# Optimization experiments

Hardware: AMD Instinct MI355X
Metric: run time of the kernel (lower is better)

The kernel has to match this reference:

```python
import math
import jax, jax.numpy as jnp
from jax import lax

D_MODEL = 1024
BATCH = 32
SEQ = 256
DEPTH = 2
DEC_BATCH = 8
DEC_SEQ = 1024
PAST_LEN = 256

GRID_W = 64
HEAD_DIM = 64
N_Q_HEADS = 8
N_KV_HEADS = 2
Q_PER_KV = N_Q_HEADS // N_KV_HEADS
ATTN_WIDTH = N_Q_HEADS * HEAD_DIM
KV_WIDTH = N_KV_HEADS * HEAD_DIM
FOURIER_WIDTH = D_MODEL // 4
FOURIER_GROUPS = 4
FOURIER_GROUP_DIM = FOURIER_WIDTH // FOURIER_GROUPS
HYENA_WIDTH = D_MODEL // 4
HYENA_ORDER = 2
HYENA_PROJ = (HYENA_ORDER + 1) * HYENA_WIDTH
SHORT_CONV = 3
HYENA_EMB_DIM = 33
HYENA_BANDS = (HYENA_EMB_DIM - 1) // 2
HYENA_FILTER_WIDTH = 64
HYENA_MIN_DECAY = 3.07
HYENA_MAX_DECAY = 15.35
MIX_WIDTH = FOURIER_WIDTH + HYENA_WIDTH + ATTN_WIDTH
IN_WIDTH = FOURIER_WIDTH + HYENA_PROJ + ATTN_WIDTH + 2 * KV_WIDTH
WINDOW = 128
BLOCK = 128
ROPE_BASE = 10000.0
D_FF = 2816
N_SUB = 3
RMS_EPS = 1e-6


F32 = jnp.float32


def rmsnorm(x, g):
    xf = x.astype(F32)
    y = xf * lax.rsqrt(jnp.mean(xf * xf, axis=-1, keepdims=True) + RMS_EPS)
    return (y * g.astype(F32)).astype(x.dtype)


def modulation(cvec, w, b):
    m = jax.nn.silu(cvec) @ w + b
    return m.reshape(m.shape[0], 1, N_SUB, 3, D_MODEL)


def swiglu(h, wg, wu, wd):
    return (jax.nn.silu(h @ wg) * (h @ wu)) @ wd


def fourier_mix(u):
    b, n, _ = u.shape
    uf = u.astype(F32).reshape(b, n, FOURIER_GROUPS, FOURIER_GROUP_DIM)
    y = jnp.fft.fft2(uf, axes=(1, 3), norm='ortho').real
    return y.reshape(b, n, FOURIER_WIDTH).astype(u.dtype)


def short_conv(x, w):
    n = x.shape[1]
    pad = SHORT_CONV // 2
    xp = jnp.pad(x, ((0, 0), (pad, pad), (0, 0)))
    return sum(xp[:, i:i + n] * w[i] for i in range(SHORT_CONV))


def hyena_filters(n, w1, b1, w2, b2, w3, freq, decay):
    d = jnp.arange(n, dtype=F32)
    t = jnp.linspace(0.0, 1.0, n, dtype=F32)[:, None]
    f = jnp.linspace(1e-4, HYENA_BANDS - 1, HYENA_BANDS, dtype=F32)
    ang = (2.0 * math.pi / n) * d[:, None] * f[None, :]
    feats = jnp.concatenate([t, jnp.cos(ang), -jnp.sin(ang)], axis=-1)
    fr = freq.astype(F32)
    h = jnp.sin(fr * (feats @ w1.astype(F32) + b1.astype(F32)))
    h = jnp.sin(fr * (h @ w2.astype(F32) + b2.astype(F32)))
    h = (h @ w3.astype(F32)).reshape(n, 2, HYENA_ORDER, HYENA_WIDTH)
    window = jnp.exp(-t[:, :, None] * jnp.abs(decay.astype(F32))[None])
    h = h * window[:, None]
    fwd, bwd = h[:, 0], h[:, 1]
    return jnp.concatenate([fwd, jnp.zeros_like(fwd[:1]), bwd[:0:-1]], axis=0)


def fft_long_conv(u, k, bias):
    n = u.shape[1]
    uf = jnp.fft.rfft(u.astype(F32), n=2 * n, axis=1)
    kf = jnp.fft.rfft(k, n=2 * n, axis=0)
    y = jnp.fft.irfft(uf * kf[None], n=2 * n, axis=1)[:, :n] / (2 * n)
    return (y + u.astype(F32) * bias.astype(F32)).astype(u.dtype)


def hyena_mix(u, conv_w, w1, b1, w2, b2, w3, freq, decay, bias):
    z = short_conv(u, conv_w)
    v, g1, g2 = jnp.split(z, HYENA_ORDER + 1, axis=-1)
    k = hyena_filters(u.shape[1], w1, b1, w2, b2, w3, freq, decay)
    z = g1 * fft_long_conv(v, k[:, 0], bias[0])
    return g2 * fft_long_conv(z, k[:, 1], bias[1])


def rope_half(x, ang):
    c = jnp.cos(ang)[None, :, None, :]
    s = jnp.sin(ang)[None, :, None, :]
    x1, x2 = jnp.split(x.astype(F32), 2, axis=-1)
    return jnp.concatenate([x1 * c - x2 * s, x2 * c + x1 * s], axis=-1)


def axial_rope(x):
    n = x.shape[1]
    rows = n // GRID_W
    row = jnp.repeat(jnp.arange(rows, dtype=F32), GRID_W)
    col = jnp.tile(jnp.arange(GRID_W, dtype=F32), rows)
    half = HEAD_DIM // 2
    inv = ROPE_BASE ** (-jnp.arange(0, half, 2, dtype=F32) / half)
    xr, xc = jnp.split(x, 2, axis=-1)
    out = jnp.concatenate([rope_half(xr, row[:, None] * inv[None]),
                           rope_half(xc, col[:, None] * inv[None])], axis=-1)
    return out.astype(x.dtype)


def latent_attention(q, k, v, ck, cv, sink):
    b, n = q.shape[:2]
    nb = n // BLOCK
    c_len = ck.shape[1]
    scale = HEAD_DIM ** -0.5
    qb = q.reshape(b, nb, BLOCK, N_KV_HEADS, Q_PER_KV, HEAD_DIM)
    pad = ((0, 0), (BLOCK, BLOCK), (0, 0), (0, 0))
    kb = jnp.pad(k, pad).reshape(b, nb + 2, BLOCK, N_KV_HEADS, HEAD_DIM)
    vb = jnp.pad(v, pad).reshape(b, nb + 2, BLOCK, N_KV_HEADS, HEAD_DIM)
    band = lambda t: jnp.concatenate([t[:, :-2], t[:, 1:-1], t[:, 2:]], axis=2)
    kband, vband = band(kb), band(vb)
    qi = jnp.arange(BLOCK)
    kj = jnp.arange(3 * BLOCK)
    blk = jnp.arange(nb)
    rel = kj[None, :] - BLOCK - qi[:, None]
    kpos = (blk[:, None] - 1) * BLOCK + kj[None, :]
    valid = (jnp.abs(rel) <= WINDOW)[None] & ((kpos >= 0) & (kpos < n))[:, None, :]
    s_loc = jnp.einsum('bnqhgd,bnshd->bnhgqs', qb, kband, preferred_element_type=F32) * scale
    s_loc = jnp.where(valid[None, :, None, None], s_loc, -jnp.inf)
    s_ctx = jnp.einsum('bnqhgd,bchd->bnhgqc', qb, ck, preferred_element_type=F32) * scale
    s_sink = jnp.broadcast_to(sink.astype(F32).reshape(N_KV_HEADS, Q_PER_KV)[None, None, :, :, None, None],
                              s_loc.shape[:-1] + (1,))
    p = jax.nn.softmax(jnp.concatenate([s_loc, s_ctx, s_sink], axis=-1), axis=-1)
    s_w = 3 * BLOCK
    o = (jnp.einsum('bnhgqs,bnshd->bnqhgd', p[..., :s_w].astype(v.dtype), vband)
         + jnp.einsum('bnhgqc,bchd->bnqhgd', p[..., s_w:s_w + c_len].astype(cv.dtype), cv))
    return o.reshape(b, n, ATTN_WIDTH)


def context_attention(q, k, v, sink):
    b, c_len = q.shape[:2]
    nq = c_len // BLOCK
    scale = HEAD_DIM ** -0.5
    qb = q.reshape(b, nq, BLOCK, N_KV_HEADS, Q_PER_KV, HEAD_DIM).transpose(1, 0, 2, 3, 4, 5)
    sink_col = sink.astype(F32).reshape(N_KV_HEADS, Q_PER_KV)

    def one_block(qblk):
        s = jnp.einsum('bqhgd,bchd->bhgqc', qblk, k, preferred_element_type=F32) * scale
        s_sink = jnp.broadcast_to(sink_col[None, :, :, None, None], s.shape[:-1] + (1,))
        p = jax.nn.softmax(jnp.concatenate([s, s_sink], axis=-1), axis=-1)[..., :c_len]
        return jnp.einsum('bhgqc,bchd->bqhgd', p.astype(v.dtype), v)

    o = lax.map(one_block, qb)
    return o.transpose(1, 0, 2, 3, 4, 5).reshape(b, c_len, ATTN_WIDTH)


def trunk_layer(x, m, latent, ctx_k, ctx_v, g, wg, wu, wd, w_in, w_out, conv_w,
                f_w1, f_b1, f_w2, f_b2, f_w3, f_freq, decay, hbias, sink):
    b, n, _ = x.shape
    h = rmsnorm(x, g[0]) * (1 + m[:, :, 0, 1]) + m[:, :, 0, 0]
    x = x + 0.5 * m[:, :, 0, 2] * rmsnorm(swiglu(h, wg[0], wu[0], wd[0]), g[1])
    h = rmsnorm(x, g[2]) * (1 + m[:, :, 1, 1]) + m[:, :, 1, 0]
    p = h @ w_in
    o1 = FOURIER_WIDTH
    o2 = o1 + HYENA_PROJ
    o3 = o2 + ATTN_WIDTH
    o4 = o3 + KV_WIDTH
    y_f = fourier_mix(p[..., :o1])
    y_h = hyena_mix(p[..., o1:o2], conv_w, f_w1, f_b1, f_w2, f_b2, f_w3, f_freq, decay, hbias)
    q = p[..., o2:o3].reshape(b, n, N_Q_HEADS, HEAD_DIM)
    k = p[..., o3:o4].reshape(b, n, N_KV_HEADS, HEAD_DIM)
    v = p[..., o4:].reshape(b, n, N_KV_HEADS, HEAD_DIM)
    if latent:
        y_a = latent_attention(axial_rope(q), axial_rope(k), v, ctx_k, ctx_v, sink)
    else:
        y_a = context_attention(q, k, v, sink)
    y = jnp.concatenate([y_f, y_h, y_a], axis=-1) @ w_out
    x = x + m[:, :, 1, 2] * rmsnorm(y, g[3])
    h = rmsnorm(x, g[4]) * (1 + m[:, :, 2, 1]) + m[:, :, 2, 0]
    x = x + 0.5 * m[:, :, 2, 2] * rmsnorm(swiglu(h, wg[1], wu[1], wd[1]), g[5])
    return x, k, v


def setup_inputs(seed: int = 0) -> dict:
    key = jax.random.key(seed)
    ks = jax.random.split(key, 24)
    nrm = lambda k, shape, s: jax.random.normal(k, shape, F32) * s
    kv_cache_shape = (DEC_BATCH, DEPTH, PAST_LEN, N_KV_HEADS, HEAD_DIM)
    return {
        'x_prompt': nrm(ks[0], (BATCH, SEQ, D_MODEL), 1.0),
        'x_sample': nrm(ks[1], (DEC_BATCH, DEC_SEQ, D_MODEL), 1.0),
        'cache_k': nrm(ks[2], kv_cache_shape, 1.0),
        'cache_v': nrm(ks[3], kv_cache_shape, 1.0),
        'c': nrm(ks[4], (DEC_BATCH, D_MODEL), 1.0),
        'c_ctx': nrm(ks[5], (D_MODEL,), 1.0),
        'w_mod': nrm(ks[6], (DEPTH, D_MODEL, 3 * N_SUB * D_MODEL), 0.5 * D_MODEL ** -0.5),
        'b_mod': nrm(ks[7], (DEPTH, 3 * N_SUB * D_MODEL), 0.02),
        'norm_g': 1.0 + nrm(ks[8], (DEPTH, 2 * N_SUB, D_MODEL), 0.05),
        'ffn_w_gate': nrm(ks[9], (DEPTH, 2, D_MODEL, D_FF), D_MODEL ** -0.5),
        'ffn_w_up': nrm(ks[10], (DEPTH, 2, D_MODEL, D_FF), D_MODEL ** -0.5),
        'ffn_w_down': nrm(ks[11], (DEPTH, 2, D_FF, D_MODEL), D_FF ** -0.5),
        'w_in': nrm(ks[12], (DEPTH, D_MODEL, IN_WIDTH), D_MODEL ** -0.5),
        'w_out': nrm(ks[13], (DEPTH, MIX_WIDTH, D_MODEL), MIX_WIDTH ** -0.5),
        'hyena_conv_w': nrm(ks[14], (DEPTH, SHORT_CONV, HYENA_PROJ), SHORT_CONV ** -0.5),
        'hyena_f_w1': nrm(ks[15], (DEPTH, HYENA_EMB_DIM, HYENA_FILTER_WIDTH), HYENA_EMB_DIM ** -0.5),
# ... rest of the reference not shown
```

## Files before the change

### kernel.hip

```cpp
#include <hip/hip_runtime.h>
#include <hip/hip_cooperative_groups.h>
#include <cstdio>
namespace cg = cooperative_groups;

#define LAS __attribute__((address_space(3)))
#ifndef DUP_PA
#define DUP_PA 1
#endif
#ifndef DUP_PB
#define DUP_PB 1
#endif
#ifndef DUP_PC
#define DUP_PC 1
#endif
#ifndef DUP_PD
#define DUP_PD 1
#endif
#ifndef DUP_HY
#define DUP_HY 1
#endif
#ifndef DUP_AT
#define DUP_AT 1
#endif
#ifndef DUP_GEMM
// ... 312 lines not shown
                else { const int b = (u.pm - 32) >> 2; base = HT + HT_LAT + ((size_t)b * 768 + c0) * 1024; sch = 1024; t0 = r0 - NCTX - b * 1024; }
            }
#pragma unroll
            for (int ai = 0; ai < 2; ++ai)
#pragma unroll
                for (int m = 0; m < 4; ++m) {
                    const int t = t0 + ai * 128 + m * 16;
#pragma unroll
                    for (int bj = 0; bj < 2; ++bj)
#pragma unroll
                        for (int n = 0; n < 2; ++n) {
                            const int ch = bj * 128 + wc * 32 + n * 16 + 4 * fq;
                            const f32x4 v = acc[ai][bj][m][n];
#pragma unroll
                            for (int e = 0; e < 4; ++e) base[(size_t)(ch + e) * sch + t] = f2bf(v[e]);
                        }
                }
        } else {
            const int blk = wc & 1;
#pragma unroll
            for (int ai = 0; ai < 2; ++ai)
#pragma unroll
                for (int m = 0; m < 4; ++m) {
                    const int row = r0 + ai * 128 + m * 16;
                    f32x4 cs0 = {1.f, 0.f, 1.f, 0.f}, cs1 = {1.f, 0.f, 1.f, 0.f};
                    if (lat) { const int t = row & 1023; const int pos = blk ? (t & 63) : (t >> 6);
                        const f32x4* rp = (const f32x4*)(rope + (size_t)(pos * 16 + 4 * fq) * 2); cs0 = rp[0]; cs1 = rp[1]; }
#pragma unroll
                    for (int bj = 0; bj < 2; ++bj) {
                        f32x4 x1 = acc[ai][bj][m][0], x2 = acc[ai][bj][m][1];
                        const bool isv = (pn == 7 && bj == 1);
                        const bool isk = (pn == 7 && bj == 0);
                        const int cc = bj * 128 + wc * 32 + 4 * fq;
                        if ((isk || isv) && !lat) {
                            const int b = row >> 8, t = row & 255;
                            float* dst = (isk ? newk : newv) + (((size_t)b * 2 + layer) * 256 + t) * 128 + (cc & 127);
                            *(f32x4*)dst = x1; *(f32x4*)(dst + 16) = x2;
                        }
                        if (!isv) {
                            f32x4 o1, o2;
                            o1[0] = x1[0] * cs0[0] - x2[0] * cs0[1]; o2[0] = x2[0] * cs0[0] + x1[0] * cs0[1];
                            o1[1] = x1[1] * cs0[2] - x2[1] * cs0[3]; o2[1] = x2[1] * cs0[2] + x1[1] * cs0[3];
                            o1[2] = x1[2] * cs1[0] - x2[2] * cs1[1]; o2[2] = x2[2] * cs1[0] + x1[2] * cs1[1];
                            o1[3] = x1[3] * cs1[2] - x2[3] * cs1[3]; o2[3] = x2[3] * cs1[2] + x1[3] * cs1[3];
                            x1 = o1; x2 = o2;
                        }
                        bf16_t* dst;
                        if (pn < 7) { x1 *= 0.125f; x2 *= 0.125f; dst = QB + (size_t)row * 512 + (pn - 5) * 256 + cc; }
                        else if (isk) dst = KB + (size_t)row * 128 + cc;
                        else {
                            bf16_t* vb; size_t n_;
                            if (!lat) { vb = VB + (size_t)(row >> 8) * 128 * 256 + (row & 255); n_ = 256; } else { vb = VB + VT_LAT + (size_t)((row - NCTX) >> 10) * 128 * 1024 + (row & 1023); n_ = 1024; }
                            const int c0 = cc - 128;
#pragma unroll
                            for (int e = 0; e < 4; ++e) { vb[(size_t)(c0 + e) * n_] = f2bf(x1[e]); vb[(size_t)(c0 + 16 + e) * n_] = f2bf(x2[e]); }
                            continue;
                        }
                        u32x2 w1, w2; w1.x = cvt_pk_bf16(x1[0], x1[1]); w1.y = cvt_pk_bf16(x1[2], x1[3]); w2.x = cvt_pk_bf16(x2[0], x2[1]); w2.y = cvt_pk_bf16(x2[2], x2[3]);
                        *(u32x2*)dst = w1; *(u32x2*)(dst + 16) = w2;
                    }
                }
        }
    }
};
struct EpiFourier {
    bf16_t* YC; int rowbase, n;
    __device__ __forceinline__ void operator()(const f32x4 (&acc)[2][2][4][2], const pg8::Unit& u, int wr, int wc, int fr, int fq) const {
        const int kp0 = u.pm * 256 + wr * 64 + fr; const int b = u.pn;
#pragma unroll
        for (int ai = 0; ai < 2; ++ai)
#pragma unroll
            for (int m = 0; m < 4; ++m) {
                bf16_t* rowp = YC + (size_t)(rowbase + b * n + kp0 + ai * 128 + m * 16) * 1024 + wc * 32 + 4 * fq;
#pragma unroll
                for (int bj = 0; bj < 2; ++bj)
#pragma unroll
                    for (int nn = 0; nn < 2; ++nn) { const f32x4 v = acc[ai][bj][m][nn]; u32x2 w; w.x = cvt_pk_bf16(v[0], v[1]); w.y = cvt_pk_bf16(v[2], v[3]);
                        *(u32x2*)(rowp + bj * 128 + nn * 16) = w; }
            }
    }
};

struct TrUnit { const float* src; bf16_t* dst; int ld, k0, cbase, Kd, r0, perm; };
__device__ __forceinline__ TrUnit tr_unit(const Params& p, int u) {
    constexpr int U_GU = 4 * 44 * 16, U_D = 4 * 8 * 44, U_OUT = 2 * 8 * 16;
    TrUnit t; unsigned char* ws = p.ws;
    if (u < U_GU) { const int ls = u / (44 * 16), rem = u % (44 * 16), rg = rem / 16, kb = rem % 16; const int pn = rg >> 1, half = rg & 1;
        t.src = (half ? p.in[10] : p.in[9]) + (size_t)ls * 1024 * DFF; t.ld = DFF; t.k0 = kb * 64; t.cbase = pn * 128; t.dst = (bf16_t*)(ws + OFF_WGU + ls * SZ_WGU); t.Kd = 1024; t.r0 = rg * 128; t.perm = 1; }
    else if (u < U_GU + U_D) { const int v = u - U_GU; const int ls = v / (8 * 44), rem = v % (8 * 44), rg = rem / 44, kb = rem % 44;
        t.src = p.in[11] + (size_t)ls * DFF * 1024; t.ld = 1024; t.k0 = kb * 64; t.cbase = rg * 128; t.dst = (bf16_t*)(ws + OFF_WD + ls * SZ_WD); t.Kd = DFF; t.r0 = rg * 128; t.perm = 1; }
    else if (u < U_GU + U_D + U_OUT) { const int v = u - U_GU - U_D; const int l = v / 128, rem = v % 128, rg = rem / 16, kb = rem % 16;
        t.src = p.in[13] + (size_t)l * 1024 * 1024; t.ld = 1024; t.k0 = kb * 64; t.cbase = rg * 128; t.dst = (bf16_t*)(ws + OFF_WOUT + l * SZ_WOUT); t.Kd = 1024; t.r0 = rg * 128; t.perm = 1; }
    else { const int v = u - U_GU - U_D - U_OUT; const int l = v / (12 * 16), rem = v % (12 * 16), rg = rem / 16, kb = rem % 16;
        t.src = p.in[12] + (size_t)l * 1024 * INW; t.ld = INW; t.k0 = kb * 64; t.cbase = 256 + rg * 128; t.dst = (bf16_t*)(ws + OFF_WIN + l * SZ_WIN); t.Kd = 1024; t.r0 = 512 + rg * 128; t.perm = 0; }
    return t;
}
__device__ __forceinline__ void tr_load(const TrUnit& t, int tid, f32x4 (&v)[4]) {
#pragma unroll
    for (int i = 0; i < 4; ++i) { const int idx = tid + 512 * i, kk = idx >> 5, c4 = idx & 31;
        v[i] = *(const f32x4*)(t.src + (size_t)(t.k0 + kk) * t.ld + t.cbase + c4 * 4); }
}
__device__ void phase_prep(const Params& p, float* lds) {
    const int tid = opaque_tid(), nb = gridDim.x, bid = blockIdx.x;
    unsigned char* ws = p.ws;
    {
        constexpr int NU = 4 * 44 * 16 + 4 * 8 * 44 + 2 * 8 * 16 + 2 * 12 * 16;
        constexpr int TS = 132;
        f32x4 v[4];
        int u = bid;
        TrUnit cur; if (u < NU) { cur = tr_unit(p, u); tr_load(cur, tid, v); }
        while (u < NU) {
#pragma unroll
            for (int i = 0; i < 4; ++i) { const int idx = tid + 512 * i, kk = idx >> 5, c4 = idx & 31; *(f32x4*)(lds + kk * TS + c4 * 4) = v[i]; }
            __syncthreads();
            const int un = u + nb; TrUnit nxt = cur;
            if (un < NU) { nxt = tr_unit(p, un); tr_load(nxt, tid, v); }
            { const int rr = tid >> 2, kc = tid & 3; const int cc = cur.perm ? ((rr & ~31) + perm32(rr & 31)) : rr;
                float x[16];
#pragma unroll
                for (int j = 0; j < 16; ++j) x[j] = lds[(kc * 16 + j) * TS + cc];
                u32x4 w0, w1; w0.x = pk_bf16(x[0], x[1]); w0.y = pk_bf16(x[2], x[3]); w0.z = pk_bf16(x[4], x[5]); w0.w = pk_bf16(x[6], x[7]);
                w1.x = pk_bf16(x[8], x[9]); w1.y = pk_bf16(x[10], x[11]); w1.z = pk_bf16(x[12], x[13]); w1.w = pk_bf16(x[14], x[15]);
                bf16_t* d = cur.dst + (size_t)(cur.r0 + rr) * cur.Kd + cur.k0 + kc * 16;
                *(u32x4*)d = w0; *(u32x4*)(d + 8) = w1; }
            __syncthreads();
            cur = nxt; u = un;
        }
    }
    __syncthreads();
    {
        float* tab = lds;
        if (tid < 64) { float sv, cv; sincosf(PI2 * (float)tid / 64.f, &sv, &cv); tab[tid] = cv; tab[64 + tid] = sv; }
        __syncthreads();
        const int lane = tid & 63, wv = tid >> 6;
        for (int u = bid * 8 + wv; u < 8192; u += nb * 8) {
            const int l = u >> 12, k = (u >> 2) & 1023, g = u & 3;
            const float* wrow = p.in[12] + ((size_t)l * 1024 + k) * INW + g * 64;
            const float wv_ = wrow[lane];
            float ac = 0.f, as = 0.f;
#pragma unroll 16
            for (int c = 0; c < 64; ++c) { const float w = __shfl(wv_, c); const int idx = (c * lane) & 63; ac += w * tab[idx]; as += w * tab[64 + idx]; }
            bf16_t* bt = (bf16_t*)(ws + OFF_WIN + l * SZ_WIN);
            bt[(size_t)(g * 64 + lane) * 1024 + k] = f2bf(ac);
            bt[(size_t)(256 + g * 64 + lane) * 1024 + k] = f2bf(as);
        }
        __syncthreads();
    }
    {
        float* sc = lds;
        float* part = lds + 12 * 1024;
        for (int i = tid; i < 9 * 1024; i += NTHREADS) { const int bc = i >> 10, k = i & 1023; const float cv = bc == 0 ? p.in[5][k] : p.in[4][(bc - 1) * 1024 + k]; sc[k * 12 + bc] = cv / (1.0f + expf(-cv)); }
        __syncthreads();
        for (int cb = bid; cb < 256; cb += nb) {
            const int gc0 = cb * 72, l = gc0 / 9216, j0 = gc0 % 9216;
            const int cg = tid % 18, kg = tid / 18;
            if (kg < 28) {
                f32x4 a[9];
#pragma unroll
                for (int i = 0; i < 9; ++i) a[i] = (f32x4){0.f, 0.f, 0.f, 0.f};
                const float* wp = p.in[6] + (size_t)l * 1024 * 9216 + j0 + cg * 4;
#pragma unroll 4
                for (int k = kg; k < 1024; k += 28) { const f32x4 w = *(const f32x4*)(wp + (size_t)k * 9216);
                    const f32x4 s0 = *(const f32x4*)(sc + k * 12), s1 = *(const f32x4*)(sc + k * 12 + 4); const float s8 = sc[k * 12 + 8];
                    a[0] += w * s0[0]; a[1] += w * s0[1]; a[2] += w * s0[2]; a[3] += w * s0[3]; a[4] += w * s1[0]; a[5] += w * s1[1]; a[6] += w * s1[2]; a[7] += w * s1[3]; a[8] += w * s8; }
#pragma unroll
                for (int i = 0; i < 9; ++i)
#pragma unroll
                    for (int e = 0; e < 4; ++e) part[(kg * 72 + cg * 4 + e) * 9 + i] = a[i][e];
            }
            __syncthreads();
            for (int i = tid; i < 72 * 9; i += NTHREADS) { const int c2 = i / 9, bc = i % 9; float s = 0.f;
#pragma unroll
                for (int g = 0; g < 28; ++g) s += part[(g * 72 + c2) * 9 + bc];
                ((float*)(ws + OFF_MOD))[((size_t)l * 9 + bc) * 9216 + j0 + c2] = s + p.in[7][l * 9216 + j0 + c2]; }
            __syncthreads();
        }
    }
    __syncthreads();
    {
        const int lane = tid & 63, wv = tid >> 6;
        float* h2s = lds;
        const int u0 = bid * 10; const int l = u0 / 1280;
        if (u0 < 2560) {
            const float* w1 = p.in[15] + l * 33 * 64; const float* b1 = p.in[16] + l * 64; const float* w2 = p.in[17] + l * 64 * 64; const float* b2 = p.in[18] + l * 64;
            const float* w3 = p.in[19] + (size_t)l * 64 * 1024; const float fr = p.in[20][l * 64 + lane];
            for (int q = wv; q < 10; q += 8) {
                const int rem = (u0 + q) % 1280; const int pass = rem >= 256; const int n = pass ? 1024 : 256; const int d = pass ? rem - 256 : rem;
                const float tt = (float)d / (float)(n - 1);
                float feat = 0.f;
                if (lane == 0) feat = tt;
                else if (lane < 33) { const int j = (lane - 1) & 15; const float fj = 1e-4f + (float)j * ((15.0f - 1e-4f) / 15.0f); const float ang = (PI2 / (float)n) * (float)d * fj;
                    feat = lane < 17 ? cosf(ang) : -sinf(ang); }
                float a1 = b1[lane];
#pragma unroll
                for (int i = 0; i < 33; ++i) a1 += __shfl(feat, i) * w1[i * 64 + lane];
                const float h1 = sinf(fr * a1);
                float a2 = b2[lane];
#pragma unroll
                for (int i = 0; i < 64; ++i) a2 += __shfl(h1, i) * w2[i * 64 + lane];
                h2s[lane * 12 + q] = sinf(fr * a2);
            }
            __syncthreads();
            float acc[2][10];
#pragma unroll
            for (int q = 0; q < 10; ++q) { acc[0][q] = 0.f; acc[1][q] = 0.f; }
#pragma unroll 8
            for (int i = 0; i < 64; ++i) {
                const float wa = w3[i * 1024 + tid], wb = w3[i * 1024 + 512 + tid];
                const f32x4 ha = *(const f32x4*)(h2s + i * 12), hb = *(const f32x4*)(h2s + i * 12 + 4); const float h8 = h2s[i * 12 + 8], h9 = h2s[i * 12 + 9];
                acc[0][0] += ha[0] * wa; acc[0][1] += ha[1] * wa; acc[0][2] += ha[2] * wa; acc[0][3] += ha[3] * wa; acc[0][4] += hb[0] * wa; acc[0][5] += hb[1] * wa; acc[0][6] += hb[2] * wa; acc[0][7] += hb[3] * wa; acc[0][8] += h8 * wa; acc[0][9] += h9 * wa;
                acc[1][0] += ha[0] * wb; acc[1][1] += ha[1] * wb; acc[1][2] += ha[2] * wb; acc[1][3] += ha[3] * wb; acc[1][4] += hb[0] * wb; acc[1][5] += hb[1] * wb; acc[1][6] += hb[2] * wb; acc[1][7] += hb[3] * wb; acc[1][8] += h8 * wb; acc[1][9] += h9 * wb;
            }
            const int ord = (tid >> 8) & 1, c = tid & 255;
            const float dec = fabsf(p.in[21][(l * 2 + ord) * 256 + c]);
            bf16_t* gl = (bf16_t*)(ws + OFF_FILT) + (size_t)l * G_L;
#pragma unroll
            for (int q = 0; q < 10; ++q) {
                const int rem = (u0 + q) % 1280; const int pass = rem >= 256; const int n = pass ? 1024 : 256; const int d = pass ? rem - 256 : rem;
                const float tt = (float)d / (float)(n - 1); const float win = expf(-tt * dec) / (float)(2 * n);
                bf16_t* g = gl + (pass ? G_CTX : 0) + ((size_t)ord * 256 + c) * (2 * n);
                g[n - 1 - d] = f2bf(acc[0][q] * win);
                g[d == 0 ? 2 * n - 1 : n - 1 + d] = d == 0 ? (bf16_t)0 : f2bf(acc[1][q] * win);
            }
        }
        __syncthreads();
    }
    __syncthreads();
    {
        bf16_t* FC = (bf16_t*)(ws + OFF_FC); bf16_t* FL = (bf16_t*)(ws + OFF_FL);
        const int gt = bid * NTHREADS + tid, gn = nb * NTHREADS;
        for (int i = gt; i < 256 * 512 + 1024 * 2048; i += gn) {
            int n, k, col; bf16_t* dst;
            if (i < 256 * 512) { n = 256; k = i >> 9; col = i & 511; dst = FC + i; } else { const int j = i - 256 * 512; n = 1024; k = j >> 11; col = j & 2047; dst = FL + j; }
            const int s = col >= n, t = col - s * n; const int ph = (k * t) & (n - 1);
            float sv, cv; sincosf(PI2 * (float)ph / (float)n, &sv, &cv);
            const float sc = rsqrtf(64.0f * (float)n);
            *dst = f2bf((s ? -sv : cv) * sc);
        }
        { bf16_t* CK = (bf16_t*)(ws + OFF_CKB); bf16_t* CV = (bf16_t*)(ws + OFF_CVT);
            for (int i = gt; i < 2 * 8 * 256 * 128; i += gn) {
                { const int c = i & 127, key = (i >> 7) & 255, b = (i >> 15) & 7, l = i >> 18;
                    CK[i] = f2bf(p.in[2][(((size_t)b * 2 + l) * 256 + key) * 128 + c]); }
                { const int key = i & 255, c = (i >> 8) & 127, b = (i >> 15) & 7, l = i >> 18;
                    CV[i] = f2bf(p.in[3][(((size_t)b * 2 + l) * 256 + key) * 128 + c]); }
            } }
        if (bid == 0) for (int i = tid; i < 64 * 16; i += NTHREADS) { const int pos = i >> 4, j = i & 15; const float inv = powf(10000.0f, -(float)(2 * j) / 32.0f);
            float sv, cv; sincosf((float)pos * inv, &sv, &cv); float* rp = (float*)(ws + OFF_ROPE); rp[2 * i] = cv; rp[2 * i + 1] = sv; }
    }
    __syncthreads();
}

template <int MODE>
__device__ void phase_row(const Params& p, int lpost, int spost, int lpre, int spre) {
    const int tid_ = opaque_tid(); const int lane = tid_ & 63, wv = tid_ >> 6;
    const float* mod = (const float*)(p.ws + OFF_MOD);
    const bf16_t* Y = (const bf16_t*)(p.ws + OFF_Y); const float* ssq = (const float*)(p.ws + OFF_SSQ);
    bf16_t* H = (bf16_t*)(p.ws + OFF_H);
    const float factor = (spost == 1) ? 1.0f : 0.5f;
    const int stride = gridDim.x * 8;
    for (int row0 = blockIdx.x * 8 + wv; row0 < NTOK; row0 += 2 * stride) {
        f32x4 x[2][4]; u32x2 yv[2][4]; f32x4 sq[2][4]; int bc[2]; bool ok[2];
#pragma unroll
        for (int q = 0; q < 2; ++q) {
            const int row = row0 + q * stride; ok[q] = row < NTOK; const int rw = ok[q] ? row : row0;
            bc[q] = rw < NCTX ? 0 : 1 + ((rw - NCTX) >> 10);
            if (MODE == 0) { const float* src = rw < NCTX ? p.in[0] + (size_t)rw * D : p.in[1] + (size_t)(rw - NCTX) * D;
#pragma unroll
                for (int j = 0; j < 4; ++j) x[q][j] = *(const f32x4*)(src + j * 256 + lane * 4); }
            else {
#pragma unroll
                for (int j = 0; j < 4; ++j) { x[q][j] = *(const f32x4*)(p.out + (size_t)rw * D + j * 256 + lane * 4); yv[q][j] = *(const u32x2*)(Y + (size_t)rw * D + j * 256 + lane * 4); }
                const f32x4* sp = (const f32x4*)(ssq + (size_t)rw * 16);
#pragma unroll
                for (int j = 0; j < 4; ++j) sq[q][j] = sp[j];
            }
        }
#pragma unroll
        for (int q = 0; q < 2; ++q) {
            const int row = row0 + q * stride;
            if (!ok[q]) continue;
            float* xr = p.out + (size_t)row * D;
            if (MODE != 0) {
                float tot = 0.f;
#pragma unroll
                for (int j = 0; j < 4; ++j) tot += (sq[q][j][0] + sq[q][j][1]) + (sq[q][j][2] + sq[q][j][3]);
                const float rstd = rsqrtf(tot * (1.0f / 1024.0f) + EPS) * factor;
                const float* gate = mod + ((size_t)lpost * 9 + bc[q]) * 9216 + spost * 3072 + 2048;
                const float* gp = p.in[8] + (lpost * 6 + 2 * spost + 1) * 1024;
#pragma unroll
                for (int j = 0; j < 4; ++j) { const int c = j * 256 + lane * 4;
                    const f32x4 gt = *(const f32x4*)(gate + c), gg = *(const f32x4*)(gp + c);
                    x[q][j][0] += gt[0] * gg[0] * rstd * __uint_as_float(yv[q][j].x << 16);
                    x[q][j][1] += gt[1] * gg[1] * rstd * __uint_as_float(yv[q][j].x & 0xFFFF0000u);
                    x[q][j][2] += gt[2] * gg[2] * rstd * __uint_as_float(yv[q][j].y << 16);
                    x[q][j][3] += gt[3] * gg[3] * rstd * __uint_as_float(yv[q][j].y & 0xFFFF0000u); }
            }
#pragma unroll
            for (int j = 0; j < 4; ++j) *(f32x4*)(xr + j * 256 + lane * 4) = x[q][j];
            if (MODE != 2) {
                float s = 0.f;
#pragma unroll
                for (int j = 0; j < 4; ++j) s += x[q][j][0] * x[q][j][0] + x[q][j][1] * x[q][j][1] + x[q][j][2] * x[q][j][2] + x[q][j][3] * x[q][j][3];
#pragma unroll
                for (int o = 32; o >= 1; o >>= 1) s += __shfl_xor(s, o);
                const float rs = rsqrtf(s * (1.0f / 1024.0f) + EPS);
                const float* mb = mod + ((size_t)lpre * 9 + bc[q]) * 9216 + spre * 3072;
                const float* gp = p.in[8] + (lpre * 6 + 2 * spre) * 1024;
#pragma unroll
                for (int j = 0; j < 4; ++j) { const int c = j * 256 + lane * 4;
                    const f32x4 sh = *(const f32x4*)(mb + c), scl = *(const f32x4*)(mb + 1024 + c), gg = *(const f32x4*)(gp + c);
                    f32x4 hh;
#pragma unroll
                    for (int e = 0; e < 4; ++e) hh[e] = x[q][j][e] * rs * gg[e] * (1.0f + scl[e]) + sh[e];
                    u32x2 w; w.x = pk_bf16(hh[0], hh[1]); w.y = pk_bf16(hh[2], hh[3]);
                    *(u32x2*)(H + (size_t)row * D + c) = w; }
            }
        }
    }
}

constexpr int AT_KROWB = 144;
constexpr int AT_VROWB_A = 784, AT_VROWB_B = 528;
constexpr int AT_OFF_V = 320 * AT_KROWB;
struct AttnState { f32x16 O0, O1; float m, lsum; };
template <bool MASK>
__device__ __forceinline__ void attn_tiles(AttnState& st, const bf16x8 (&qf)[4], const LAS unsigned char* Kl, const LAS unsigned char* Vl, int vrowb, int t0, int t1, int dk0, int r, int h) {
    for (int t = t0; t < t1; ++t) {
        const LAS unsigned char* kp = Kl + (t * 32 + r) * AT_KROWB + h * 16;
        bf16x8 kf[4];
#pragma unroll
        for (int kk = 0; kk < 4; ++kk) kf[kk] = *(const LAS bf16x8*)(kp + kk * 32);
        const LAS unsigned char* vp = Vl + r * vrowb + (t * 32 + 4 * h) * 2;
        u32x2 vraw[2][2][2];
#pragma unroll
        for (int dt = 0; dt < 2; ++dt)
#pragma unroll
            for (int s = 0; s < 2; ++s)
#pragma unroll
                for (int q = 0; q < 2; ++q) vraw[dt][s][q] = *(const LAS u32x2*)(vp + dt * 32 * vrowb + (16 * s + 8 * q) * 2);
        f32x16 S;
#pragma unroll
        for (int i = 0; i < 16; ++i) S[i] = 0.f;
#pragma unroll
        for (int kk = 0; kk < 4; ++kk) S = __builtin_amdgcn_mfma_f32_32x32x16_bf16(kf[kk], qf[kk], S, 0, 0, 0);
        if (MASK) {
            const int dk = dk0 + t * 32;
            if (dk <= -128 || dk >= 128) {
#pragma unroll
                for (int i = 0; i < 16; ++i) { const int j = (i & 3) + 8 * (i >> 2) + 4 * h; int dd = dk + j - r; if (dd < 0) dd = -dd; if (dd > 128) S[i] = -1e30f; }
            }
        }
        float mx = S[0];
#pragma unroll
        for (int i = 1; i < 16; ++i) mx = fmaxf(mx, S[i]);
        mx = fmaxf(mx, __shfl_xor(mx, 32));
        const float mn = fmaxf(st.m, mx), corr = __expf(st.m - mn);
        st.m = mn;
        float rs = 0.f;
#pragma unroll
        for (int i = 0; i < 16; ++i) { S[i] = __expf(S[i] - mn); rs += S[i]; }
        rs += __shfl_xor(rs, 32);
        st.lsum = st.lsum * corr + rs;
#pragma unroll
        for (int i = 0; i < 16; ++i) { st.O0[i] *= corr; st.O1[i] *= corr; }
        bf16x8 pf[2];
#pragma unroll
        for (int s = 0; s < 2; ++s) { u32x4 w; w.x = pk_bf16(S[8 * s], S[8 * s + 1]); w.y = pk_bf16(S[8 * s + 2], S[8 * s + 3]); w.z = pk_bf16(S[8 * s + 4], S[8 * s + 5]); w.w = pk_bf16(S[8 * s + 6], S[8 * s + 7]);
            pf[s] = __builtin_bit_cast(bf16x8, w); }
#pragma unroll
        for (int s = 0; s < 2; ++s) {
            u32x4 a0; a0.x = vraw[0][s][0].x; a0.y = vraw[0][s][0].y; a0.z = vraw[0][s][1].x; a0.w = vraw[0][s][1].y;
            u32x4 a1; a1.x = vraw[1][s][0].x; a1.y = vraw[1][s][0].y; a1.z = vraw[1][s][1].x; a1.w = vraw[1][s][1].y;
            st.O0 = __builtin_amdgcn_mfma_f32_32x32x16_bf16(__builtin_bit_cast(bf16x8, a0), pf[s], st.O0, 0, 0, 0);
            st.O1 = __builtin_amdgcn_mfma_f32_32x32x16_bf16(__builtin_bit_cast(bf16x8, a1), pf[s], st.O1, 0, 0, 0);
        }
    }
}
__device__ __forceinline__ void attn_unit(const Params& p, int l, int u, LAS unsigned char* lds, int tid) {
    const int lane = tid & 63, wv = tid >> 6, r = lane & 31, h = lane >> 5;
    const bf16_t* QB = (const bf16_t*)(p.ws + OFF_QB); const bf16_t* KB = (const bf16_t*)(p.ws + OFF_KB); const bf16_t* VT = (const bf16_t*)(p.ws + OFF_VB);
    const bf16_t* CK = (const bf16_t*)(p.ws + OFF_CKB); const bf16_t* CV = (const bf16_t*)(p.ws + OFF_CVT);
// ... 97 lines not shown
#pragma unroll
        for (int e = 0; e < 8; ++e) z[e] = x[e] * w0 + x[e + 1] * w1 + x[e + 2] * w2;
        u32x4 o; o.x = pk_bf16(z[0], z[1]); o.y = pk_bf16(z[2], z[3]); o.z = pk_bf16(z[4], z[5]); o.w = pk_bf16(z[6], z[7]);
        LAS unsigned char* dst = w == 0 ? lds + OFF_U + b * UROWB + (PAD + t0) * 2 : lds + (w == 1 ? OFF_G1 : OFF_G2) + (b * n + t0) * 2;
        *(LAS u32x4*)dst = o;
    }
    if (PAD > 0) {
        constexpr int FR = PAD / 8, BK_ = (UROWB / 2 - PAD - n) / 8;
        for (int q = tid; q < 2 * NB * (FR + BK_); q += NTHREADS) {
            const int buf = q / (NB * (FR + BK_)), rem = q % (NB * (FR + BK_)), b = rem / (FR + BK_), k = rem % (FR + BK_);
            const int e0 = k < FR ? k * 8 : PAD + n + (k - FR) * 8;
            *(LAS u32x4*)(lds + (buf ? OFF_U2 : OFF_U) + b * UROWB + e0 * 2) = (u32x4){0u, 0u, 0u, 0u};
        }
    }
    __syncthreads();
    if (tid < 2 * (2 * n / 8)) { const int o = tid / (2 * n / 8), k = tid % (2 * n / 8);
        const u32x4 lo = *(const LAS u32x4*)(lds + OFF_GS + o * GSB + k * 16), hi = *(const LAS u32x4*)(lds + OFF_GS + o * GSB + k * 16 + 16);
        const unsigned d[8] = {lo.x, lo.y, lo.z, lo.w, hi.x, hi.y, hi.z, hi.w};
        LAS unsigned char* fdst = lds + (o ? OFF_F1 : OFF_F0) + k * 16;
#pragma unroll
        for (int s = 0; s < 8; ++s) { u32x4 w;
            if ((s & 1) == 0) { w.x = d[s / 2]; w.y = d[s / 2 + 1]; w.z = d[s / 2 + 2]; w.w = d[s / 2 + 3]; }
            else { w.x = __builtin_amdgcn_alignbyte(d[s / 2 + 1], d[s / 2], 2); w.y = __builtin_amdgcn_alignbyte(d[s / 2 + 2], d[s / 2 + 1], 2);
                   w.z = __builtin_amdgcn_alignbyte(d[s / 2 + 3], d[s / 2 + 2], 2); w.w = __builtin_amdgcn_alignbyte(d[s / 2 + 4], d[s / 2 + 3], 2); }
            *(LAS u32x4*)(fdst + s * LENB) = w; }
    }
    __syncthreads();
    const int bcol = NB == 8 ? (r >> 2) : r, ioff = NB == 8 ? (r & 3) : 0, I0 = wv * NI, Icol = I0 + ioff;
    const int si = (7 - r) & 7;
    const int Dlo = I0 + NI - 1 - (NBLK - 1) - (NI - 1), Dhi = I0 + NI - 1;
    bf16_t* YC = (bf16_t*)(p.ws + OFF_YCAT);
#pragma unroll
    for (int o = 0; o < 2; ++o) {
        const LAS unsigned char* ap = lds + (o ? OFF_F1 : OFF_F0) + si * LENB + (n - 1 - r + 8 * h - si) * 2 - 64 * Dlo;
        const LAS unsigned char* bp = lds + (o ? OFF_U2 : OFF_U) + bcol * UROWB + (PAD + 32 * Icol + 8 * h) * 2 - 64 * Dlo;
        f32x16 acc;
#pragma unroll
        for (int i = 0; i < 16; ++i) acc[i] = 0.f;
#pragma unroll 4
        for (int D = Dlo; D <= Dhi; ++D) {
            const bf16x8 a0 = *(const LAS bf16x8*)ap, a1 = *(const LAS bf16x8*)(ap + 32);
            const bf16x8 b0 = *(const LAS bf16x8*)bp, b1 = *(const LAS bf16x8*)(bp + 32);
            acc = __builtin_amdgcn_mfma_f32_32x32x16_bf16(a0, b0, acc, 0, 0, 0);
            acc = __builtin_amdgcn_mfma_f32_32x32x16_bf16(a1, b1, acc, 0, 0, 0);
            ap -= 64; bp -= 64;
        }
        const float bias = p.in[22][(l * 2 + o) * 256 + c];
#pragma unroll
        for (int g = 0; g < 4; ++g) {
            const int t0 = 32 * Icol + 8 * g + 4 * h;
            const u32x2 uin = *(const LAS u32x2*)(lds + (o ? OFF_U2 : OFF_U) + bcol * UROWB + (PAD + t0) * 2);
            const u32x2 gin = *(const LAS u32x2*)(lds + (o ? OFF_G2 : OFF_G1) + (bcol * n + t0) * 2);
            float y[4];
            y[0] = __uint_as_float(gin.x << 16) * (acc[4 * g] + bias * __uint_as_float(uin.x << 16));
            y[1] = __uint_as_float(gin.x & 0xFFFF0000u) * (acc[4 * g + 1] + bias * __uint_as_float(uin.x & 0xFFFF0000u));
            y[2] = __uint_as_float(gin.y << 16) * (acc[4 * g + 2] + bias * __uint_as_float(uin.y << 16));
            y[3] = __uint_as_float(gin.y & 0xFFFF0000u) * (acc[4 * g + 3] + bias * __uint_as_float(uin.y & 0xFFFF0000u));
            if (o == 0) { u32x2 w; w.x = pk_bf16(y[0], y[1]); w.y = pk_bf16(y[2], y[3]);
                *(LAS u32x2*)(lds + OFF_U2 + bcol * UROWB + (PAD + t0) * 2) = w; }
            else { bf16_t* dst = YC + (size_t)(rowbase + bcol * n + t0) * 1024 + 256 + c;
#pragma unroll
                for (int e = 0; e < 4; ++e) dst[(size_t)e * 1024] = f2bf(y[e]); }
        }
        __syncthreads();
    }
}
__device__ void hyena_mfma(const Params& p, int l, LAS unsigned char* lds) {
    const int tid = opaque_tid();
    const bf16_t* HT = (const bf16_t*)(p.ws + OFF_HT);
    const bf16_t* gl = (const bf16_t*)(p.ws + OFF_FILT) + (size_t)l * G_L;
    for (int u = blockIdx.x; u < 512; u += gridDim.x) {
        if (u < 256) hyena_unit<8, 32>(p, l, u, HT + HT_LAT, NCTX, gl + G_CTX, lds, tid);
        else hyena_unit<32, 8>(p, l, u - 256, HT, 0, gl, lds, tid);
    }
}


struct OneUnit { int pm, pn;
    __device__ __forceinline__ bool next(int i, pg8::Unit& u) const { if (i) return false; u.pm = pm; u.pn = pn; return true; }
    __device__ __forceinline__ void a_ready(const pg8::Unit&) const {}
    __device__ __forceinline__ void done(const pg8::Unit&) const {} };
__device__ void mixer_phase(const Params& p, int l, LAS unsigned char* lds) {
    constexpr int NU = 32 + 256 + 256 + 32 + 256 + 256;
    unsigned char* ws = p.ws;
    unsigned* ctr = (unsigned*)(ws + OFF_BAR) + 64 * l;
    volatile LAS unsigned* slot = (volatile LAS unsigned*)(lds + 149 * 1024 + 8);
    const bf16_t* HT = (const bf16_t*)(ws + OFF_HT);
    const bf16_t* gl = (const bf16_t*)(ws + OFF_FILT) + (size_t)l * G_L;
    int u = blockIdx.x;
    while (u < NU) {
        unsigned ticket = 0;
        if (threadIdx.x == 0) ticket = __hip_atomic_fetch_add(ctr, 1u, __ATOMIC_RELAXED, __HIP_MEMORY_SCOPE_AGENT);
        const int tid = opaque_tid();
        if (u < 32) {
            pg8::Gemm g{(const bf16_t*)(ws + OFF_FL), (const bf16_t*)(ws + OFF_ZT) + ZT_LAT, 1024, 2048, 2048, 2048, 2048};
            OneUnit S{u & 3, u >> 2}; EpiFourier E{(bf16_t*)(ws + OFF_YCAT), NCTX, 1024};
            pg8::gemm_phase(lds, g, S, E);
        } else if (u < 288) attn_unit(p, l, u - 32, lds, tid);
        else if (u < 544) hyena_unit<8, 32>(p, l, u - 288, HT + HT_LAT, NCTX, gl + G_CTX, lds, tid);
        else if (u < 576) {
            pg8::Gemm g{(const bf16_t*)(ws + OFF_FC), (const bf16_t*)(ws + OFF_ZT), 256, 8192, 512, 512, 512};
            OneUnit S{0, u - 544}; EpiFourier E{(bf16_t*)(ws + OFF_YCAT), 0, 256};
            pg8::gemm_phase(lds, g, S, E);
        } else if (u < 832) attn_unit(p, l, 256 + (u - 576), lds, tid);
        else hyena_unit<32, 8>(p, l, u - 832, HT, 0, gl, lds, tid);
        if (threadIdx.x == 0) *slot = ticket + 256u;
        __syncthreads();
        u = (int)*slot;
        __syncthreads();
    }
}

__global__ void __launch_bounds__(NTHREADS, 2) fwd_megakernel(Params p) {
    extern __shared__ __attribute__((aligned(16))) unsigned char shm[];
    cg::grid_group grid = cg::this_grid();
    LAS unsigned char* lds = (LAS unsigned char*)shm;
    float* ldsf = (float*)shm;
    unsigned char* ws = p.ws;
    const int G = gridDim.x, c = blockIdx.x;

    volatile LAS unsigned* xst = (volatile LAS unsigned*)(lds + 149 * 1024);
    if (threadIdx.x < 4) xst[threadIdx.x] = 0u;
    __syncthreads();
    const XcdBarrier xb = xcd_barrier_post((unsigned*)(ws + OFF_BAR), xst);
    for (int _d = 0; _d < DUP_PREP; ++_d) { phase_prep(p, ldsf); __syncthreads(); }
    if (p.ws == nullptr) grid.sync();
    GSYNC();
    phase_row<0>(p, 0, 0, 0, 0);
    GSYNC();
    for (int l = 0; l < 2; ++l) {
        for (int s = 0; s < 3; ++s) {
            if (s != 1) {
                const int fs = s >> 1;
                { pg8::Gemm g{(const bf16_t*)(ws + OFF_H), (const bf16_t*)(ws + OFF_WGU + (l * 2 + fs) * SZ_WGU), NTOK, 5632, 1024, 1024, 1024};
                    pg8::StaticOrder S; S.init(g.M, g.N, G, c); EpiSwiglu E{(bf16_t*)(ws + OFF_ACT)};
                    for (int _d = 0; _d < DUP_GEMM; ++_d) pg8::gemm_phase(lds, g, S, E); }
                GSYNC();
                { pg8::Gemm g{(const bf16_t*)(ws + OFF_ACT), (const bf16_t*)(ws + OFF_WD + (l * 2 + fs) * SZ_WD), NTOK, 1024, DFF, DFF, DFF};
                    pg8::StaticOrder S; S.init(g.M, g.N, G, c); EpiYssq E{(bf16_t*)(ws + OFF_Y), (float*)(ws + OFF_SSQ)};
                    for (int _d = 0; _d < DUP_GEMM; ++_d) pg8::gemm_phase(lds, g, S, E); }
                GSYNC();
            } else {
                { pg8::Gemm g{(const bf16_t*)(ws + OFF_H), (const bf16_t*)(ws + OFF_WIN + l * SZ_WIN), NTOK, 2048, 1024, 1024, 1024};
                    pg8::StaticOrder S; S.init(g.M, g.N, G, c);
                    EpiWin E{(bf16_t*)(ws + OFF_ZT), (bf16_t*)(ws + OFF_HT), (bf16_t*)(ws + OFF_QB), (bf16_t*)(ws + OFF_KB), (bf16_t*)(ws + OFF_VB), (const float*)(ws + OFF_ROPE),
                             p.out + (size_t)NTOK * D, p.out + (size_t)NTOK * D + (size_t)32 * 2 * 256 * 128, l};
                    for (int _d = 0; _d < DUP_GEMM; ++_d) pg8::gemm_phase(lds, g, S, E); }
                GSYNC();
                mixer_phase(p, l, lds);
                GSYNC();
                { pg8::Gemm g{(const bf16_t*)(ws + OFF_YCAT), (const bf16_t*)(ws + OFF_WOUT + l * SZ_WOUT), NTOK, 1024, 1024, 1024, 1024};
                    pg8::StaticOrder S; S.init(g.M, g.N, G, c); EpiYssq E{(bf16_t*)(ws + OFF_Y), (float*)(ws + OFF_SSQ)};
                    for (int _d = 0; _d < DUP_GEMM; ++_d) pg8::gemm_phase(lds, g, S, E); }
                GSYNC();
            }
            if (l == 1 && s == 2) phase_row<2>(p, l, s, 0, 0);
            else { const int ln = s == 2 ? l + 1 : l, sn = s == 2 ? 0 : s + 1; phase_row<1>(p, l, s, ln, sn); }
            if (!(l == 1 && s == 2)) GSYNC();
        }
    }
}

extern "C" void kernel_launch(void* const* d_in, const int* in_sizes, int n_in, void* d_out, int out_size, void* d_ws, size_t ws_size, hipStream_t stream) {
    constexpr int LDS_BYTES = 149 * 1024 + 256;
    static int grid_blocks = 0;
    if (!grid_blocks) {
        if (n_in != 24 || ws_size < WS_END) { fprintf(stderr, "kernel_launch: bad inputs (n_in %d) or workspace too small (%zu < %zu)\n", n_in, ws_size, (size_t)WS_END); grid_blocks = -1; return; }
        int dev = 0, cus = 0, per_cu = 0;
        hipGetDevice(&dev);
        hipDeviceGetAttribute(&cus, hipDeviceAttributeMultiprocessorCount, dev);
        if (hipFuncSetAttribute((const void*)fwd_megakernel, hipFuncAttributeMaxDynamicSharedMemorySize, LDS_BYTES) != hipSuccess) fprintf(stderr, "kernel_launch: hipFuncSetAttribute failed\n");
        hipOccupancyMaxActiveBlocksPerMultiprocessor(&per_cu, (const void*)fwd_megakernel, NTHREADS, LDS_BYTES);
        if (per_cu < 1) { fprintf(stderr, "kernel_launch: occupancy query says %d blocks per CU\n", per_cu); per_cu = 1; }
        (void)hipGetLastError();
        grid_blocks = cus * per_cu;
        if (grid_blocks > 256) grid_blocks = 256;
    }
    if (grid_blocks < 0) return;
    Params p{};
    for (int i = 0; i < 24; ++i) p.in[i] = (const float*)d_in[i];
    p.out = (float*)d_out; p.ws = (unsigned char*)d_ws;
    (void)hipMemsetAsync((unsigned char*)d_ws + OFF_BAR, 0, 16384, stream);
    void* args[] = {&p};
    hipError_t e = hipLaunchCooperativeKernel((const void*)fwd_megakernel, dim3(grid_blocks), dim3(NTHREADS), args, LDS_BYTES, stream);
    if (e != hipSuccess) fprintf(stderr, "cooperative launch failed: %s (grid %d)\n", hipGetErrorString(e), grid_blocks);
}
```

Before: 1.848 ms.

## Defer weight transposes into idle blocks of gate/up GEMM phases

The upfront fp32-to-bf16 weight transpose/convert in the prep phase now handles only the first layer's gate/up weights. The rest (down, W_in tail, W_out, later gate/up) is split into slots that blocks left idle after each gate/up GEMM process before the next grid sync, overlapping the conversion with GEMM tail imbalance. The initial row pass also skips writing x to the output and the next pass reads it directly from the inputs. The risk is that the slot schedule must finish each weight before first use, and the idle-block count must be positive for the chosen grid size.

```diff
diff --git a/kernel.hip b/kernel.hip
--- a/kernel.hip
+++ b/kernel.hip
@@ -418,51 +418,59 @@
 };
 
 struct TrUnit { const float* src; bf16_t* dst; int ld, k0, cbase, Kd, r0, perm; };
-__device__ __forceinline__ TrUnit tr_unit(const Params& p, int u) {
-    constexpr int U_GU = 4 * 44 * 16, U_D = 4 * 8 * 44, U_OUT = 2 * 8 * 16;
+__device__ __forceinline__ TrUnit tr_unit_g(const Params& p, int kind, int idx, int w) {
     TrUnit t; unsigned char* ws = p.ws;
-    if (u < U_GU) { const int ls = u / (44 * 16), rem = u % (44 * 16), rg = rem / 16, kb = rem % 16; const int pn = rg >> 1, half = rg & 1;
-        t.src = (half ? p.in[10] : p.in[9]) + (size_t)ls * 1024 * DFF; t.ld = DFF; t.k0 = kb * 64; t.cbase = pn * 128; t.dst = (bf16_t*)(ws + OFF_WGU + ls * SZ_WGU); t.Kd = 1024; t.r0 = rg * 128; t.perm = 1; }
-    else if (u < U_GU + U_D) { const int v = u - U_GU; const int ls = v / (8 * 44), rem = v % (8 * 44), rg = rem / 44, kb = rem % 44;
-        t.src = p.in[11] + (size_t)ls * DFF * 1024; t.ld = 1024; t.k0 = kb * 64; t.cbase = rg * 128; t.dst = (bf16_t*)(ws + OFF_WD + ls * SZ_WD); t.Kd = DFF; t.r0 = rg * 128; t.perm = 1; }
-    else if (u < U_GU + U_D + U_OUT) { const int v = u - U_GU - U_D; const int l = v / 128, rem = v % 128, rg = rem / 16, kb = rem % 16;
-        t.src = p.in[13] + (size_t)l * 1024 * 1024; t.ld = 1024; t.k0 = kb * 64; t.cbase = rg * 128; t.dst = (bf16_t*)(ws + OFF_WOUT + l * SZ_WOUT); t.Kd = 1024; t.r0 = rg * 128; t.perm = 1; }
-    else { const int v = u - U_GU - U_D - U_OUT; const int l = v / (12 * 16), rem = v % (12 * 16), rg = rem / 16, kb = rem % 16;
-        t.src = p.in[12] + (size_t)l * 1024 * INW; t.ld = INW; t.k0 = kb * 64; t.cbase = 256 + rg * 128; t.dst = (bf16_t*)(ws + OFF_WIN + l * SZ_WIN); t.Kd = 1024; t.r0 = 512 + rg * 128; t.perm = 0; }
+    if (kind == 0) { const int rg = w / 16, kb = w % 16; const int pn = rg >> 1, half = rg & 1;
+        t.src = (half ? p.in[10] : p.in[9]) + (size_t)idx * 1024 * DFF; t.ld = DFF; t.k0 = kb * 64; t.cbase = pn * 128; t.dst = (bf16_t*)(ws + OFF_WGU + idx * SZ_WGU); t.Kd = 1024; t.r0 = rg * 128; t.perm = 1; }
+    else if (kind == 1) { const int rg = w / 44, kb = w % 44;
+        t.src = p.in[11] + (size_t)idx * DFF * 1024; t.ld = 1024; t.k0 = kb * 64; t.cbase = rg * 128; t.dst = (bf16_t*)(ws + OFF_WD + idx * SZ_WD); t.Kd = DFF; t.r0 = rg * 128; t.perm = 1; }
+    else if (kind == 2) { const int rg = w / 16, kb = w % 16;
+        t.src = p.in[13] + (size_t)idx * 1024 * 1024; t.ld = 1024; t.k0 = kb * 64; t.cbase = rg * 128; t.dst = (bf16_t*)(ws + OFF_WOUT + idx * SZ_WOUT); t.Kd = 1024; t.r0 = rg * 128; t.perm = 1; }
+    else { const int rg = w / 16, kb = w % 16;
+        t.src = p.in[12] + (size_t)idx * 1024 * INW; t.ld = INW; t.k0 = kb * 64; t.cbase = 256 + rg * 128; t.dst = (bf16_t*)(ws + OFF_WIN + idx * SZ_WIN); t.Kd = 1024; t.r0 = 512 + rg * 128; t.perm = 0; }
     return t;
+}
+__device__ __forceinline__ int tr_slot_count(int slot) { return slot == 0 ? 704 : slot == 1 ? 1376 : slot == 2 ? 1248 : slot == 3 ? 1184 : 352; }
+__device__ __forceinline__ TrUnit tr_unit(const Params& p, int slot, int v) {
+    if (slot == 0) return tr_unit_g(p, 0, 0, v);
+    if (slot == 1) { if (v < 352) return tr_unit_g(p, 1, 0, v); v -= 352; if (v < 192) return tr_unit_g(p, 3, 0, v); v -= 192; if (v < 128) return tr_unit_g(p, 2, 0, v); return tr_unit_g(p, 0, 1, v - 128); }
+    if (slot == 2) { if (v < 352) return tr_unit_g(p, 1, 1, v); v -= 352; if (v < 704) return tr_unit_g(p, 0, 2, v); return tr_unit_g(p, 3, 1, v - 704); }
+    if (slot == 3) { if (v < 352) return tr_unit_g(p, 1, 2, v); v -= 352; if (v < 128) return tr_unit_g(p, 2, 1, v); return tr_unit_g(p, 0, 3, v - 128); }
+    return tr_unit_g(p, 1, 3, v);
 }
 __device__ __forceinline__ void tr_load(const TrUnit& t, int tid, f32x4 (&v)[4]) {
 #pragma unroll
     for (int i = 0; i < 4; ++i) { const int idx = tid + 512 * i, kk = idx >> 5, c4 = idx & 31;
         v[i] = *(const f32x4*)(t.src + (size_t)(t.k0 + kk) * t.ld + t.cbase + c4 * 4); }
+}
+__device__ __forceinline__ void tr_slot(const Params& p, float* lds, int slot, int blk, int nblk, int tid) {
+    const int NU = tr_slot_count(slot);
+    constexpr int TS = 132;
+    f32x4 v[4];
+    int u = blk;
+    TrUnit cur; if (u < NU) { cur = tr_unit(p, slot, u); tr_load(cur, tid, v); }
+    while (u < NU) {
+#pragma unroll
+        for (int i = 0; i < 4; ++i) { const int idx = tid + 512 * i, kk = idx >> 5, c4 = idx & 31; *(f32x4*)(lds + kk * TS + c4 * 4) = v[i]; }
+        __syncthreads();
+        const int un = u + nblk; TrUnit nxt = cur;
+        if (un < NU) { nxt = tr_unit(p, slot, un); tr_load(nxt, tid, v); }
+        { const int rr = tid >> 2, kc = tid & 3; const int cc = cur.perm ? ((rr & ~31) + perm32(rr & 31)) : rr;
+            float x[16];
+#pragma unroll
+            for (int j = 0; j < 16; ++j) x[j] = lds[(kc * 16 + j) * TS + cc];
+            u32x4 w0, w1; w0.x = pk_bf16(x[0], x[1]); w0.y = pk_bf16(x[2], x[3]); w0.z = pk_bf16(x[4], x[5]); w0.w = pk_bf16(x[6], x[7]);
+            w1.x = pk_bf16(x[8], x[9]); w1.y = pk_bf16(x[10], x[11]); w1.z = pk_bf16(x[12], x[13]); w1.w = pk_bf16(x[14], x[15]);
+            bf16_t* d = cur.dst + (size_t)(cur.r0 + rr) * cur.Kd + cur.k0 + kc * 16;
+            *(u32x4*)d = w0; *(u32x4*)(d + 8) = w1; }
+        __syncthreads();
+        cur = nxt; u = un;
+    }
 }
 __device__ void phase_prep(const Params& p, float* lds) {
     const int tid = opaque_tid(), nb = gridDim.x, bid = blockIdx.x;
     unsigned char* ws = p.ws;
-    {
-        constexpr int NU = 4 * 44 * 16 + 4 * 8 * 44 + 2 * 8 * 16 + 2 * 12 * 16;
-        constexpr int TS = 132;
-        f32x4 v[4];
-        int u = bid;
-        TrUnit cur; if (u < NU) { cur = tr_unit(p, u); tr_load(cur, tid, v); }
-        while (u < NU) {
-#pragma unroll
-            for (int i = 0; i < 4; ++i) { const int idx = tid + 512 * i, kk = idx >> 5, c4 = idx & 31; *(f32x4*)(lds + kk * TS + c4 * 4) = v[i]; }
-            __syncthreads();
-            const int un = u + nb; TrUnit nxt = cur;
-            if (un < NU) { nxt = tr_unit(p, un); tr_load(nxt, tid, v); }
-            { const int rr = tid >> 2, kc = tid & 3; const int cc = cur.perm ? ((rr & ~31) + perm32(rr & 31)) : rr;
-                float x[16];
-#pragma unroll
-                for (int j = 0; j < 16; ++j) x[j] = lds[(kc * 16 + j) * TS + cc];
-                u32x4 w0, w1; w0.x = pk_bf16(x[0], x[1]); w0.y = pk_bf16(x[2], x[3]); w0.z = pk_bf16(x[4], x[5]); w0.w = pk_bf16(x[6], x[7]);
-                w1.x = pk_bf16(x[8], x[9]); w1.y = pk_bf16(x[10], x[11]); w1.z = pk_bf16(x[12], x[13]); w1.w = pk_bf16(x[14], x[15]);
-                bf16_t* d = cur.dst + (size_t)(cur.r0 + rr) * cur.Kd + cur.k0 + kc * 16;
-                *(u32x4*)d = w0; *(u32x4*)(d + 8) = w1; }
-            __syncthreads();
-            cur = nxt; u = un;
-        }
-    }
+    tr_slot(p, lds, 0, bid, nb, tid);
     __syncthreads();
     {
         float* tab = lds;
@@ -604,8 +612,9 @@
 #pragma unroll
                 for (int j = 0; j < 4; ++j) x[q][j] = *(const f32x4*)(src + j * 256 + lane * 4); }
             else {
-#pragma unroll
-                for (int j = 0; j < 4; ++j) { x[q][j] = *(const f32x4*)(p.out + (size_t)rw * D + j * 256 + lane * 4); yv[q][j] = *(const u32x2*)(Y + (size_t)rw * D + j * 256 + lane * 4); }
+                const float* xsrc = (lpost == 0 && spost == 0) ? (rw < NCTX ? p.in[0] + (size_t)rw * D : p.in[1] + (size_t)(rw - NCTX) * D) : p.out + (size_t)rw * D;
+#pragma unroll
+                for (int j = 0; j < 4; ++j) { x[q][j] = *(const f32x4*)(xsrc + j * 256 + lane * 4); yv[q][j] = *(const u32x2*)(Y + (size_t)rw * D + j * 256 + lane * 4); }
                 const f32x4* sp = (const f32x4*)(ssq + (size_t)rw * 16);
 #pragma unroll
                 for (int j = 0; j < 4; ++j) sq[q][j] = sp[j];
@@ -631,8 +640,9 @@
                     x[q][j][2] += gt[2] * gg[2] * rstd * __uint_as_float(yv[q][j].y << 16);
                     x[q][j][3] += gt[3] * gg[3] * rstd * __uint_as_float(yv[q][j].y & 0xFFFF0000u); }
             }
-#pragma unroll
-            for (int j = 0; j < 4; ++j) *(f32x4*)(xr + j * 256 + lane * 4) = x[q][j];
+            if (MODE != 0) {
+#pragma unroll
+                for (int j = 0; j < 4; ++j) *(f32x4*)(xr + j * 256 + lane * 4) = x[q][j]; }
             if (MODE != 2) {
                 float s = 0.f;
 #pragma unroll
@@ -896,7 +906,7 @@
     __device__ __forceinline__ void done(const pg8::Unit&) const {} };
 __device__ void mixer_phase(const Params& p, int l, LAS unsigned char* lds) {
     constexpr int NU = 32 + 256 + 256 + 32 + 256 + 256;
-    unsigned char* ws = p.ws;
+    unsigned char* ws = p.ws; asm volatile("" : "+s"(ws));
     unsigned* ctr = (unsigned*)(ws + OFF_BAR) + 64 * l;
     volatile LAS unsigned* slot = (volatile LAS unsigned*)(lds + 149 * 1024 + 8);
     const bf16_t* HT = (const bf16_t*)(ws + OFF_HT);
@@ -944,11 +954,14 @@
     GSYNC();
     for (int l = 0; l < 2; ++l) {
         for (int s = 0; s < 3; ++s) {
+            unsigned char* ws = p.ws; asm volatile("" : "+s"(ws));
             if (s != 1) {
                 const int fs = s >> 1;
                 { pg8::Gemm g{(const bf16_t*)(ws + OFF_H), (const bf16_t*)(ws + OFF_WGU + (l * 2 + fs) * SZ_WGU), NTOK, 5632, 1024, 1024, 1024};
                     pg8::StaticOrder S; S.init(g.M, g.N, G, c); EpiSwiglu E{(bf16_t*)(ws + OFF_ACT)};
                     for (int _d = 0; _d < DUP_GEMM; ++_d) pg8::gemm_phase(lds, g, S, E); }
+                { int cc = c, gg = G; asm volatile("" : "+s"(cc), "+s"(gg));
+                    if (cc >= 1408 - 5 * gg) { __syncthreads(); tr_slot(p, ldsf, 1 + l * 2 + fs, cc - (1408 - 5 * gg), gg - (1408 - 5 * gg), opaque_tid()); } }
                 GSYNC();
                 { pg8::Gemm g{(const bf16_t*)(ws + OFF_ACT), (const bf16_t*)(ws + OFF_WD + (l * 2 + fs) * SZ_WD), NTOK, 1024, DFF, DFF, DFF};
                     pg8::StaticOrder S; S.init(g.M, g.N, G, c); EpiYssq E{(bf16_t*)(ws + OFF_Y), (float*)(ws + OFF_SSQ)};
```

Result: faster. 1.804 ms (-2.4%).
